# Optimization experiments

Measured on AMD Instinct MI355X. Metric: run time of the kernel, lower is better.

The kernel has to match this reference:

```python
"""Hybrid decoder trunk: interleaved MoBA block-sparse attention / Conformer convolution layers, each followed by a PEER product-key expert channel mixer.

Inputs: x (BATCH, SEQ, D_MODEL) float32 plus learned parameters (see setup_inputs).
Output: (BATCH, SEQ, D_MODEL).
Layer i uses mixer (i mod 2): 0 -> MoBA attention with a shared T5 relative-position bias, 1 -> Conformer convolution module.
Every layer: x += mixer(rmsnorm(x)); x += peer(rmsnorm(x)). Final rmsnorm.
"""
import math
import jax, jax.numpy as jnp
from jax import lax

D_MODEL = 1024
BATCH = 4
SEQ = 8192
DEPTH = 2

N_MIXERS = 2
N_HEADS = 16
HEAD_DIM = D_MODEL // N_HEADS
MOBA_BLOCK = 256
MOBA_TOPK = 3
Q_CHUNK = 64
REL_BUCKETS = 32
REL_MAX_DIST = 128
CONV_WIDTH = 31
PEER_HEADS = 8
PEER_NKEYS = 128
PEER_NEXPERTS = PEER_NKEYS * PEER_NKEYS
PEER_KEY_DIM = 256
PEER_HALF = PEER_KEY_DIM // 2
PEER_TOPK = 16
PEER_CHUNK = 128
EPS = 1e-6
NEG = -1e30


def rmsnorm(x, g):
    xf = x.astype(jnp.float32)
    y = xf * lax.rsqrt(jnp.mean(xf * xf, axis=-1, keepdims=True) + EPS)
    return (y * g.astype(jnp.float32)).astype(x.dtype)


def layernorm(x, g, b):
    xf = x.astype(jnp.float32)
    mu = jnp.mean(xf, axis=-1, keepdims=True)
    var = jnp.mean(jnp.square(xf - mu), axis=-1, keepdims=True)
    y = (xf - mu) * lax.rsqrt(var + EPS)
    return (y * g.astype(jnp.float32) + b.astype(jnp.float32)).astype(x.dtype)


def t5_bucket(dist):
    """dist = q_pos - k_pos (int32); causal T5 bucketing into REL_BUCKETS buckets."""
    max_exact = REL_BUCKETS // 2
    d = jnp.maximum(dist, 0)
    df = jnp.maximum(d, 1).astype(jnp.float32)
    large = max_exact + (jnp.log(df / max_exact) / math.log(REL_MAX_DIST / max_exact)
                         * (REL_BUCKETS - max_exact)).astype(jnp.int32)
    large = jnp.minimum(large, REL_BUCKETS - 1)
    return jnp.where(d < max_exact, d, large)


def moba_attention(h, w_qkv, w_o, rel_bias):
    B, S, D = h.shape
    qkv = h @ w_qkv
    q, k, v = jnp.split(qkv, 3, axis=-1)
    to_heads = lambda t: t.reshape(B, S, N_HEADS, HEAD_DIM).transpose(0, 2, 1, 3)
    q, k, v = to_heads(q), to_heads(k), to_heads(v)
    nb = -(-S // MOBA_BLOCK)
    pad = nb * MOBA_BLOCK - S
    k = jnp.pad(k, ((0, 0), (0, 0), (0, pad), (0, 0)))
    v = jnp.pad(v, ((0, 0), (0, 0), (0, pad), (0, 0)))
    k_blocks = k.reshape(B, N_HEADS, nb, MOBA_BLOCK, HEAD_DIM)
    v_blocks = v.reshape(B, N_HEADS, nb, MOBA_BLOCK, HEAD_DIM)
    k_mean = jnp.mean(k_blocks.astype(jnp.float32), axis=3).astype(k.dtype)
    n_sel = min(MOBA_TOPK, nb)
    scale = HEAD_DIM ** -0.5
    b_ix = jnp.arange(B)[:, None, None, None]
    h_ix = jnp.arange(N_HEADS)[:, None, None, None]
    blk_pos = jnp.arange(MOBA_BLOCK, dtype=jnp.int32)
    n_chunks = S // Q_CHUNK

    def chunk(c):
        q0 = c * Q_CHUNK
        own = q0 // MOBA_BLOCK
        qc = lax.dynamic_slice_in_dim(q, q0, Q_CHUNK, axis=2)
        q_pos = q0 + jnp.arange(Q_CHUNK, dtype=jnp.int32)
        gate = jnp.einsum('bhqd,bhnd->bhqn', qc, k_mean).astype(jnp.float32)
        past = jnp.arange(nb) < own
        gate = jnp.where(past, gate, NEG)
        _, sel = lax.top_k(gate, n_sel)
        sel_valid = sel < own
        k_sel = k_blocks[b_ix, jnp.arange(N_HEADS)[None, :, None, None], sel]
        v_sel = v_blocks[b_ix, jnp.arange(N_HEADS)[None, :, None, None], sel]
        s_sel = jnp.einsum('bhqd,bhqnkd->bhqnk', qc, k_sel).astype(jnp.float32) * scale
        k_pos_sel = sel[..., None] * MOBA_BLOCK + blk_pos
        bucket_sel = t5_bucket(q_pos[None, None, :, None, None] - k_pos_sel)
        bias_sel = rel_bias[h_ix[None], bucket_sel].astype(jnp.float32)
        s_sel = jnp.where(sel_valid[..., None], s_sel + bias_sel, NEG)
        k_own = lax.dynamic_slice_in_dim(k, own * MOBA_BLOCK, MOBA_BLOCK, axis=2)
        v_own = lax.dynamic_slice_in_dim(v, own * MOBA_BLOCK, MOBA_BLOCK, axis=2)
        s_own = jnp.einsum('bhqd,bhkd->bhqk', qc, k_own).astype(jnp.float32) * scale
        dist_own = q_pos[:, None] - (own * MOBA_BLOCK + blk_pos)[None, :]
        bias_own = rel_bias[:, t5_bucket(dist_own)].astype(jnp.float32)
        s_own = jnp.where(dist_own >= 0, s_own + bias_own[None], NEG)
        logits = jnp.concatenate([s_own, s_sel.reshape(B, N_HEADS, Q_CHUNK, n_sel * MOBA_BLOCK)], axis=-1)
        p = jax.nn.softmax(logits, axis=-1)
        p_own = p[..., :MOBA_BLOCK].astype(v.dtype)
        p_sel = p[..., MOBA_BLOCK:].reshape(B, N_HEADS, Q_CHUNK, n_sel, MOBA_BLOCK).astype(v.dtype)
        return (jnp.einsum('bhqk,bhkd->bhqd', p_own, v_own)
                + jnp.einsum('bhqnk,bhqnkd->bhqd', p_sel, v_sel))

    outs = lax.map(chunk, jnp.arange(n_chunks, dtype=jnp.int32))
    o = outs.transpose(1, 0, 3, 2, 4).reshape(B, S, D)
    return o @ w_o


def conformer_conv(h, w_pw1, b_pw1, w_dw, b_dw, ln_g, ln_b, w_pw2, b_pw2):
    a = h @ w_pw1 + b_pw1
    val, gate = jnp.split(a, 2, axis=-1)
    u = val * jax.nn.sigmoid(gate)
    u = lax.conv_general_dilated(u, w_dw[:, None, :], window_strides=(1,),
                                 padding=[(CONV_WIDTH - 1, 0)],
                                 dimension_numbers=('NWC', 'WIO', 'NWC'),
                                 feature_group_count=D_MODEL) + b_dw
    u = jax.nn.silu(layernorm(u, ln_g, ln_b))
    return u @ w_pw2 + b_pw2


def peer(h, w_pq, sub_keys, expert_u, expert_v):
    B, S, D = h.shape
    T = B * S
    xt = h.reshape(T, D)
    q = (xt @ w_pq).reshape(T, PEER_HEADS, 2, PEER_HALF)
    s = jnp.einsum('thcd,hcnd->thcn', q, sub_keys).astype(jnp.float32)
    top_s, top_i = lax.top_k(s, PEER_TOPK)
    cand_s = top_s[:, :, 0, :, None] + top_s[:, :, 1, None, :]
    cand_i = top_i[:, :, 0, :, None] * PEER_NKEYS + top_i[:, :, 1, None, :]
    best_s, best_pos = lax.top_k(cand_s.reshape(T, PEER_HEADS, PEER_TOPK * PEER_TOPK), PEER_TOPK)
    experts = jnp.take_along_axis(cand_i.reshape(T, PEER_HEADS, PEER_TOPK * PEER_TOPK), best_pos, axis=-1)
    gates = jax.nn.softmax(best_s, axis=-1)
    nc = T // PEER_CHUNK

    def chunk(args):
        xc, ec, gc = args
        u = expert_u[ec]
        act = jax.nn.gelu(jnp.einsum('cd,chkd->chk', xc, u))
        w = gc.astype(xc.dtype) * act
        return jnp.einsum('chk,chkd->cd', w, expert_v[ec])

    out = lax.map(chunk, (xt.reshape(nc, PEER_CHUNK, D),
                          experts.reshape(nc, PEER_CHUNK, PEER_HEADS, PEER_TOPK),
                          gates.reshape(nc, PEER_CHUNK, PEER_HEADS, PEER_TOPK)))
    return out.reshape(B, S, D)


def setup_inputs(seed: int = 0) -> dict:
    key = jax.random.key(seed)
    ks = jax.random.split(key, 24)
    n_attn = (DEPTH + 1) // 2
    n_conv = DEPTH // 2
    D = D_MODEL
    nrm = lambda k, shape, s: jax.random.normal(k, shape, jnp.float32) * s
    return {
        "x": nrm(ks[0], (BATCH, SEQ, D), 1.0),
        "rel_bias": nrm(ks[1], (N_HEADS, REL_BUCKETS), 0.2),
        "norm_mix": 1.0 + nrm(ks[2], (DEPTH, D), 0.05),
        "norm_ffn": 1.0 + nrm(ks[3], (DEPTH, D), 0.05),
        "attn_w_qkv": nrm(ks[4], (n_attn, D, 3 * D), D ** -0.5),
        "attn_w_o": nrm(ks[5], (n_attn, D, D), D ** -0.5),
        "conv_w_pw1": nrm(ks[6], (n_conv, D, 2 * D), D ** -0.5),
        "conv_b_pw1": nrm(ks[7], (n_conv, 2 * D), 0.01),
        "conv_w_dw": nrm(ks[8], (n_conv, CONV_WIDTH, D), CONV_WIDTH ** -0.5),
        "conv_b_dw": nrm(ks[9], (n_conv, D), 0.01),
        "conv_ln_g": 1.0 + nrm(ks[10], (n_conv, D), 0.05),
        "conv_ln_b": nrm(ks[11], (n_conv, D), 0.01),
        "conv_w_pw2": nrm(ks[12], (n_conv, D, D), D ** -0.5),
        "conv_b_pw2": nrm(ks[13], (n_conv, D), 0.01),
        "peer_w_q": nrm(ks[14], (DEPTH, D, PEER_HEADS * PEER_KEY_DIM), D ** -0.5),
        "peer_sub_keys": nrm(ks[15], (DEPTH, PEER_HEADS, 2, PEER_NKEYS, PEER_HALF), PEER_HALF ** -0.5),
        "peer_u": nrm(ks[16], (DEPTH, PEER_NEXPERTS, D), D ** -0.5),
        "peer_v": nrm(ks[17], (DEPTH, PEER_NEXPERTS, D), (PEER_HEADS * PEER_TOPK) ** -0.5),
        "norm_final": 1.0 + nrm(ks[18], (D,), 0.05),
    }


def reference(x, rel_bias, norm_mix, norm_ffn, attn_w_qkv, attn_w_o,
              conv_w_pw1, conv_b_pw1, conv_w_dw, conv_b_dw, conv_ln_g, conv_ln_b,
              conv_w_pw2, conv_b_pw2, peer_w_q, peer_sub_keys, peer_u, peer_v, norm_final):
    for i in range(DEPTH):
        h = rmsnorm(x, norm_mix[i])
        j = i // N_MIXERS
        if i % N_MIXERS == 0:
            mix = moba_attention(h, attn_w_qkv[j], attn_w_o[j], rel_bias)
        else:
            mix = conformer_conv(h, conv_w_pw1[j], conv_b_pw1[j], conv_w_dw[j], conv_b_dw[j],
                                 conv_ln_g[j], conv_ln_b[j], conv_w_pw2[j], conv_b_pw2[j])
        x = x + mix
        h = rmsnorm(x, norm_ffn[i])
        x = x + peer(h, peer_w_q[i], peer_sub_keys[i], peer_u[i], peer_v[i])
    return rmsnorm(x, norm_final)
```

## Files before the change

kernel.hip:

```cpp
#include <hip/hip_runtime.h>
#include <hip/hip_cooperative_groups.h>
#include <cstdio>
#include <cstdint>
namespace cg = cooperative_groups;

constexpr int BATCH = 4, SEQ = 8192, DM = 1024, NTOK = BATCH * SEQ;
constexpr int NHEAD = 16, HD = 64, MBLK = 256, NBLK = SEQ / MBLK;
constexpr int CONVW = 31;
constexpr int PH = 8, PNK = 128, PKD = 256, PHALF = 128, PTOPK = 16, NEXP = PNK * PNK;
constexpr float EPS = 1e-6f;
constexpr float LOG2E = 1.4426950408889634f;
constexpr float QSCALE = 0.125f * LOG2E;

constexpr int LDS_WTAB = 163328;
__device__ __forceinline__ int fresh_tid() {
    extern __shared__ __attribute__((aligned(16))) unsigned char lds_base_[];
    const unsigned hw = (unsigned)__builtin_amdgcn_s_getreg((5 << 11) | 4) & 63u;
    const int wv = __builtin_amdgcn_readfirstlane((int)*(volatile __attribute__((address_space(3))) unsigned*)((__attribute__((address_space(3))) unsigned char*)lds_base_ + LDS_WTAB + 4 * hw));
    int ln; asm volatile("v_mbcnt_lo_u32_b32 %0, -1, 0\n\tv_mbcnt_hi_u32_b32 %0, -1, %0" : "=v"(ln));
    int t = (wv << 6) | ln; asm volatile("" : "+v"(t)); return t; }
__device__ __forceinline__ int fresh_zero() { int z = 0; asm volatile("" : "+s"(z)); return z; }
namespace pg8 {
#define PG8_LAS __attribute__((address_space(3)))
typedef unsigned short bf16_t;
// ... 79 lines not shown
        const int row0 = u.pm * BM + wr * 64 + fr;
#pragma unroll
        for (int ai = 0; ai < 2; ++ai)
#pragma unroll
            for (int m = 0; m < 4; ++m) { const int row = row0 + ai * HALF + m * 16; float ss = 0.f;
#pragma unroll
                for (int bj = 0; bj < 2; ++bj) { const int c0 = u.pn * BM + bj * HALF + wc * 32 + 8 * fq; const size_t off = (size_t)row * 1024 + c0;
                    const u32x4 rb = __builtin_nontemporal_load((const u32x4*)(resid + off));
                    f32x4 v0 = acc[ai][bj][m][0] + (f32x4){__uint_as_float(rb.x << 16), __uint_as_float(rb.x & 0xffff0000u), __uint_as_float(rb.y << 16), __uint_as_float(rb.y & 0xffff0000u)};
                    f32x4 v1 = acc[ai][bj][m][1] + (f32x4){__uint_as_float(rb.z << 16), __uint_as_float(rb.z & 0xffff0000u), __uint_as_float(rb.w << 16), __uint_as_float(rb.w & 0xffff0000u)};
                    if (bias) { v0 += *(const f32x4*)(bias + c0); v1 += *(const f32x4*)(bias + c0 + 4); }
                    *(u32x4*)(xb + off) = pack8(v0, v1);
                    { const f32x4 s0 = __builtin_elementwise_min(__builtin_elementwise_max(v0 * 4.0f, (f32x4){-448.f, -448.f, -448.f, -448.f}), (f32x4){448.f, 448.f, 448.f, 448.f}), s1 = __builtin_elementwise_min(__builtin_elementwise_max(v1 * 4.0f, (f32x4){-448.f, -448.f, -448.f, -448.f}), (f32x4){448.f, 448.f, 448.f, 448.f});
                      int p0 = __builtin_amdgcn_cvt_pk_fp8_f32(s0[0], s0[1], 0, false); p0 = __builtin_amdgcn_cvt_pk_fp8_f32(s0[2], s0[3], p0, true);
                      int p1 = __builtin_amdgcn_cvt_pk_fp8_f32(s1[0], s1[1], 0, false); p1 = __builtin_amdgcn_cvt_pk_fp8_f32(s1[2], s1[3], p1, true);
                      u32x2 pp; pp.x = (unsigned)p0; pp.y = (unsigned)p1; *(u32x2*)(x8 + off) = pp; }
                    {
                        float am = fmaxf(fmaxf(fmaxf(fabsf(v0[0]), fabsf(v0[1])), fmaxf(fabsf(v0[2]), fabsf(v0[3]))), fmaxf(fmaxf(fabsf(v1[0]), fabsf(v1[1])), fmaxf(fabsf(v1[2]), fabsf(v1[3]))));
                        am = fmaxf(am, __shfl_xor(am, 16)); am = fmaxf(am, __shfl_xor(am, 32));
                        const float inv = am > 0.f ? 119.0f / am : 0.f; unsigned hh = 0u, ll = 0u;
#pragma unroll
                        for (int i = 0; i < 8; ++i) { const int q8 = (int)rintf((i < 4 ? v0[i & 3] : v1[i & 3]) * inv); const int lo = ((q8 + 8) & 15) - 8; const int hi = (q8 - lo) >> 4;
                            hh |= ((unsigned)hi & 15u) << (4 * i); ll |= ((unsigned)lo & 15u) << (4 * i); }
                        u32x2 qq; qq.x = hh; qq.y = ll; *(u32x2*)(xq + ((size_t)row * 128 + (c0 >> 3)) * 2) = qq;
                        if (fq == 0) xs[(size_t)row * 32 + (c0 >> 5)] = am; }
                    ss += ((v0[0] * v0[0] + v0[1] * v0[1]) + (v0[2] * v0[2] + v0[3] * v0[3])) + ((v1[0] * v1[0] + v1[1] * v1[1]) + (v1[2] * v1[2] + v1[3] * v1[3])); }
                ss += __shfl_xor(ss, 16); ss += __shfl_xor(ss, 32);
                if (fq == 0) slab[(size_t)row * 16 + u.pn * 4 + wc] = ss; }
    }
};

struct EpiScale {
    static constexpr bool PERM = true, AFTER_DRAIN = false;
    bf16_t* O; int ldc; const float* slab; const float* rinv; bool nost = false;
    __device__ __forceinline__ void operator()(const f32x4 (&acc)[2][2][4][2], const Unit& u, int wr, int wc, int fr, int fq) const {
        const int row0 = u.pm * BM + wr * 64 + fr;
#pragma unroll
        for (int ai = 0; ai < 2; ++ai)
#pragma unroll
            for (int m = 0; m < 4; ++m) { const int row = row0 + ai * HALF + m * 16; const float rs = slab ? slab_rinv(slab, row) : (rinv ? rinv[row] : 1.0f);
#pragma unroll
                for (int bj = 0; bj < 2; ++bj) { const int c0 = u.pn * BM + bj * HALF + wc * 32 + 8 * fq;
                    const int cin_ = c0 & 255; const size_t fo = ((((size_t)(row >> 5) * 8 + u.pn) * 2 + (cin_ >> 7)) * 8 + ((cin_ >> 4) & 7)) * 512 + (size_t)((((cin_ >> 3) & 1) * 32 + (row & 31)) * 8);
                    if (!nost || acc[ai][bj][m][0][0] == 123456.0f) *(u32x4*)(O + fo) = pack8(acc[ai][bj][m][0] * rs, acc[ai][bj][m][1] * rs); }
                if (m & 1) asm volatile("" ::: "memory"); }
    }
};

struct EpiGlu {
    static constexpr bool PERM = true, AFTER_DRAIN = false;
    bf16_t* UG; const float* rinv; const float* bias;
    __device__ __forceinline__ void operator()(const f32x4 (&acc)[2][2][4][2], const Unit& u, int wr, int wc, int fr, int fq) const {
        const int row0 = u.pm * BM + wr * 64 + fr; const int cv = u.pn * HALF + wc * 32 + 8 * fq;
        f32x4 bv[2], bg[2];
#pragma unroll
        for (int n = 0; n < 2; ++n) { bv[n] = *(const f32x4*)(bias + cv + 4 * n); bg[n] = *(const f32x4*)(bias + 1024 + cv + 4 * n); }
#pragma unroll
        for (int ai = 0; ai < 2; ++ai)
#pragma unroll
            for (int m = 0; m < 4; ++m) { const int row = row0 + ai * HALF + m * 16; const float rs = slab_rinv(rinv, row); f32x4 o[2];
#pragma unroll
                for (int n = 0; n < 2; ++n) { const f32x4 a = acc[ai][0][m][n] * rs + bv[n], g = acc[ai][1][m][n] * rs + bg[n];
#pragma unroll
                    for (int i = 0; i < 4; ++i) o[n][i] = a[i] * __builtin_amdgcn_rcpf(1.0f + __builtin_amdgcn_exp2f(-1.4426950408889634f * g[i])); }
                *(u32x4*)(UG + (size_t)row * 1024 + cv) = pack8(o[0], o[1]); }
    }
};

template <class Epi, class Sched, bool ALIGN_EPI = false, bool SP2 = false, bool F8 = false>
__device__ __forceinline__ void gemm_phase(PG8_LAS unsigned char* lds, const Gemm g, const Sched& S, const Epi& E) {
    const int tid = fresh_tid(), wid = __builtin_amdgcn_readfirstlane(tid >> 6), lane = tid & 63, wr = wid >> 2, wc = wid & 3, fr = lane & 15, fq = lane >> 4;
    const int K = g.K, nt = K / BK;
    unsigned voffA[2], voffB[2];
#pragma unroll
    for (int i = 0; i < 2; ++i) { int R, C; stage_rc(tid * 16 + i * 8192, R, C); const int Rb = Epi::PERM ? ((R & ~31) + perm32(R & 31)) : R;
        voffA[i] = (unsigned)(R * K + C) * 2u; voffB[i] = (unsigned)(Rb * K + C) * 2u; }
    const size_t kstep = (size_t)(BK * 2);
// ... 236 lines not shown
constexpr size_t WS_TBLQ = 19456;
constexpr int LDS_ATTQ = 163200;
constexpr size_t WS_ATTQ = 18432;
constexpr int LDS_XCC = 163824;
__device__ __forceinline__ XcdInfo xcd_info(const unsigned* census, const unsigned char* lds) {
    const int xcc = (int)*(const unsigned*)(lds + LDS_XCC); XcdInfo xi; xi.rank = (int)*(const unsigned*)(lds + LDS_XCC + 4); xi.idx = 0; xi.nx = 0; xi.nloc = 1;
    for (int j = 0; j < 16; ++j) { const int cj = (int)census[j]; if (cj > 0) { xi.nx++; if (j < xcc) xi.idx++; } if (j == xcc && cj > 0) xi.nloc = cj; }
    return xi;
}

__device__ __forceinline__ void p0_transpose_item(const float* W, int ldw, int K, int N, const float* gain, bf16* WT, int mode, LAS float* scr, int item, int lane) {
    const int nblk = N / 32, kb = item / nblk, nb = item % nblk, k0 = 64 * kb, n0 = 32 * nb;
#pragma unroll 8
    for (int i = 0; i < 32; ++i) { const int kk = 2 * i + (lane >> 5); const float g = gain ? gain[k0 + kk] : 1.0f; scr[kk * 33 + (lane & 31)] = W[(size_t)(k0 + kk) * ldw + n0 + (lane & 31)] * g; }
    asm volatile("s_waitcnt lgkmcnt(0)" ::: "memory");
    const int c = lane & 7;
#pragma unroll
    for (int j = 0; j < 4; ++j) { const int n = (lane >> 3) + 8 * j; const LAS float* s = scr + (8 * c) * 33 + n;
        v4u o; o.x = pk2(s[0 * 33], s[1 * 33]); o.y = pk2(s[2 * 33], s[3 * 33]); o.z = pk2(s[4 * 33], s[5 * 33]); o.w = pk2(s[6 * 33], s[7 * 33]);
        const int nn = n0 + n; const int drow = (mode != 1) ? nn : ((nn < 1024) ? ((nn >> 7) * 256 + (nn & 127)) : ((((nn - 1024) >> 7) * 256) + 128 + (nn & 127)));
        if (mode == 2) { float f[8];
#pragma unroll
            for (int i = 0; i < 8; ++i) f[i] = fminf(fmaxf(s[i * 33] * 64.0f, -448.f), 448.f);
            int p0 = __builtin_amdgcn_cvt_pk_fp8_f32(f[0], f[1], 0, false); p0 = __builtin_amdgcn_cvt_pk_fp8_f32(f[2], f[3], p0, true);
            int p1 = __builtin_amdgcn_cvt_pk_fp8_f32(f[4], f[5], 0, false); p1 = __builtin_amdgcn_cvt_pk_fp8_f32(f[6], f[7], p1, true);
            *(v2u*)((unsigned char*)WT + (size_t)drow * K + k0 + 8 * c) = (v2u){(unsigned)p0, (unsigned)p1}; }
        else *(v4u*)(WT + (size_t)drow * K + k0 + 8 * c) = o; }
    asm volatile("s_waitcnt lgkmcnt(0)" ::: "memory");
}

__device__ __forceinline__ void p0_prologue(const Args& A, LAS unsigned char* lds, int gw, int NGW, int wave, int lane) {
    unsigned char* ws = A.ws;
    LAS float* scr = (LAS float*)(lds + wave * 16384);
    constexpr int I_QK = 16 * 64, I_V = 16 * 32, I_O = 16 * 32, I_P1 = 16 * 64, I_P2 = 16 * 32, I_PQ = 16 * 64;
    constexpr int NITEMS = I_QK + I_V + I_O + I_P1 + I_P2 + 2 * I_PQ;
    for (int it = gw; it < NITEMS; it += NGW) {
        int r = it;
        if (r < I_QK) { p0_transpose_item(A.w_qkv, 3072, 1024, 2048, A.norm_mix, (bf16*)(ws + WS_WQK), 0, scr, r, lane); continue; } r -= I_QK;
        if (r < I_V) { p0_transpose_item(A.w_qkv + 2048, 3072, 1024, 1024, A.norm_mix, (bf16*)(ws + WS_WV), 0, scr, r, lane); continue; } r -= I_V;
        if (r < I_O) { p0_transpose_item(A.w_o, 1024, 1024, 1024, nullptr, (bf16*)(ws + WS_WO), 0, scr, r, lane); continue; } r -= I_O;
        if (r < I_P1) { p0_transpose_item(A.w_pw1, 2048, 1024, 2048, A.norm_mix + 1024, (bf16*)(ws + WS_WPW1), 1, scr, r, lane); continue; } r -= I_P1;
        if (r < I_P2) { p0_transpose_item(A.w_pw2, 1024, 1024, 1024, nullptr, (bf16*)(ws + WS_WPW2), 0, scr, r, lane); continue; } r -= I_P2;
        if (r < I_PQ) { p0_transpose_item(A.w_pq, 2048, 1024, 2048, A.norm_ffn, (bf16*)(ws + WS_WPQ), 2, scr, r, lane); continue; } r -= I_PQ;
        p0_transpose_item(A.w_pq + (size_t)1024 * 2048, 2048, 1024, 2048, A.norm_ffn + 1024, (bf16*)(ws + WS_WPQ + 4 * MiB), 2, scr, r, lane);
    }
    for (int m0 = gw; m0 < NTOK; m0 += 2 * NGW) {
        f32x4 v[2][4]; int ms[2]; ms[0] = m0; ms[1] = (m0 + NGW < NTOK) ? m0 + NGW : m0;
#pragma unroll
        for (int q = 0; q < 2; ++q) { const f32x4* xr = (const f32x4*)(A.x + (size_t)ms[q] * DM) + lane;
#pragma unroll
            for (int j = 0; j < 4; ++j) v[q][j] = xr[64 * j]; }
#pragma unroll
        for (int q = 0; q < 2; ++q) { const int m = ms[q]; float s = 0.f;
#pragma unroll
            for (int j = 0; j < 4; ++j) s += (v[q][j].x * v[q][j].x + v[q][j].y * v[q][j].y) + (v[q][j].z * v[q][j].z + v[q][j].w * v[q][j].w);
            s = wave_sum(s);
            if (lane == 0) ((float*)(ws + WS_RINV0))[m] = 1.0f / sqrtf(s * (1.0f / DM) + EPS);
            v2u* o8 = (v2u*)((bf16*)(ws + WS_R0) + (size_t)m * DM) + lane;
#pragma unroll
            for (int j = 0; j < 4; ++j) { v2u w; w.x = pk2(v[q][j].x, v[q][j].y); w.y = pk2(v[q][j].z, v[q][j].w); o8[64 * j] = w; } }
    }
    const size_t gt = (size_t)gw * 64 + lane, NGT = (size_t)NGW * 64;
    for (size_t i = gt; i < (size_t)2 * PH * 2 * PNK * PHALF / 8; i += NGT) {
        const f32x4 a = *(const f32x4*)(A.sub_keys + i * 8), b = *(const f32x4*)(A.sub_keys + i * 8 + 4);
        v4u o; o.x = pk2(a.x, a.y); o.y = pk2(a.z, a.w); o.z = pk2(b.x, b.y); o.w = pk2(b.z, b.w);
        *(v4u*)((bf16*)(ws + WS_SUBK) + i * 8) = o;
    }
}

__device__ __forceinline__ void convert_table_rows(const Args& A, unsigned char* ws, int r0, int lane) {
    f32x4 a[8][4];
#pragma unroll
    for (int q = 0; q < 8; ++q) { const int rr = r0 + q; const int e = rr & (NEXP - 1), tbl = (rr >> 14) & 1, layer = rr >> 15;
        const float* src = (tbl ? A.peer_v : A.peer_u) + ((size_t)layer * NEXP + e) * DM + lane * 16;
#pragma unroll
        for (int j = 0; j < 4; ++j) a[q][j] = *(const f32x4*)(src + 4 * j); }
#pragma unroll
    for (int q = 0; q < 8; ++q) { const int rr = r0 + q; const int e = rr & (NEXP - 1), tbl = (rr >> 14) & 1, layer = rr >> 15;
        if (!tbl) { const float* gain = A.norm_ffn + layer * 1024 + lane * 16;
#pragma unroll
            for (int j = 0; j < 4; ++j) a[q][j] *= *(const f32x4*)(gain + 4 * j); }
        float scale; v2u o;
        {
            float ss = 0.f;
#pragma unroll
            for (int j = 0; j < 4; ++j) ss += (a[q][j].x * a[q][j].x + a[q][j].y * a[q][j].y) + (a[q][j].z * a[q][j].z + a[q][j].w * a[q][j].w);
            ss = wave_sum(ss); const float rms = sqrtf(ss * (1.0f / 1024.0f));
            scale = rms > 0.f ? 0.35f * rms : 1.0f; const float inv = 1.0f / scale; o.x = 0u; o.y = 0u;
#pragma unroll
            for (int j = 0; j < 4; ++j)
#pragma unroll
                for (int i = 0; i < 4; ++i) { int qv = (int)rintf(a[q][j][i] * inv); qv = qv > 7 ? 7 : (qv < -7 ? -7 : qv); const int k = 4 * j + i;
                    if (k < 8) o.x |= ((unsigned)qv & 15u) << (4 * k); else o.y |= ((unsigned)qv & 15u) << (4 * (k - 8)); }
        }
        *(v2u*)(ws + WS_P8 + ((size_t)((layer * 2 + tbl) * 4 + (lane >> 4)) * NEXP + e) * 128 + (lane & 15) * 8) = o;
        if (lane == 0) ((float*)(ws + WS_PSC))[(layer * 2 + tbl) * NEXP + e] = scale; }
}

__device__ __forceinline__ void kstats_item(const bf16* KB, float* kmean, bf16* kmf, float* knmax, int item, int lane) {
// ... 227 lines not shown
template <int BASE, int TOT> __device__ __forceinline__ void bitonic_merge16_desc(int (&v)[TOT]) {
#pragma unroll
    for (int j = 8; j > 0; j >>= 1)
#pragma unroll
        for (int i = 0; i < 16; ++i) { const int l = i ^ j; if (l > i) { const int a = v[BASE + i], b = v[BASE + l]; v[BASE + i] = imax(a, b); v[BASE + l] = imin(a, b); } }
}
template <int BX, int BY, int TOT> __device__ __forceinline__ void merge_top16(int (&v)[TOT]) {
#pragma unroll
    for (int i = 0; i < 16; ++i) v[BX + i] = imax(v[BX + i], v[BY + 15 - i]);
    bitonic_merge16_desc<BX, TOT>(v);
}
__device__ __forceinline__ void cross_half_top16(int (&v)[16]) {
    int p[16];
#pragma unroll
    for (int i = 0; i < 16; ++i) p[i] = __shfl_xor(v[i], 32);
#pragma unroll
    for (int i = 0; i < 16; ++i) v[i] = imax(v[i], p[15 - i]);
    bitonic_merge16_desc<0, 16>(v);
}

constexpr int TBL_WGS = 8;
constexpr int TK_KEYS = 0  , TK_SCR = 65536  ;

__device__ __forceinline__ void topk_stage_keys(unsigned char* lds, const bf16* subk_h, int tid) {
    for (int p = tid; p < 4096; p += NTHREADS) { const int c = p >> 11, n = (p >> 4) & 127, d8 = p & 15; const v4u w = *(const v4u*)(subk_h + (size_t)p * 8);
        *(v4u*)(lds + TK_KEYS + (((c * 4 + (n >> 5)) * 8 + (d8 >> 1)) * 1024 + ((d8 & 1) * 32 + (n & 31)) * 16)) = w; }
}

__device__ __forceinline__ void topk_wave(unsigned char* lds, const bf16* PQ, const float* slab, unsigned short* EXPO, float* GATE, int tok0, int h, int wave, int lane) {
    const int r = lane & 31, hh = lane >> 5; const int tok = tok0 + r;
    int keys[2][16];
#pragma unroll
    for (int c = 0; c < 2; ++c) {
        bf16x8 qf[8];
        const bf16* qfr = PQ + ((((size_t)(tok0 >> 5) * 8 + h) * 2 + c) * 8) * 512 + lane * 8;
#pragma unroll
        for (int ks = 0; ks < 8; ++ks) qf[ks] = *(const bf16x8*)(qfr + ks * 512);
        int v[64];
#pragma unroll
        for (int nt = 0; nt < 4; ++nt) { f32x16 sa = {};
#pragma unroll
            for (int ks = 0; ks < 8; ++ks) { const bf16x8 kf = *(const bf16x8*)(lds + TK_KEYS + ((c * 4 + nt) * 8 + ks) * 1024 + lane * 16); sa = __builtin_amdgcn_mfma_f32_32x32x16_bf16(kf, qf[ks], sa, 0, 0, 0); }
#pragma unroll
            for (int i = 0; i < 16; ++i) { const int n = nt * 32 + (i & 3) + 8 * (i >> 2) + 4 * hh; v[nt * 16 + i] = (ord_key(sa[i]) & ~127) | (127 - n); } }
        sort16_desc<0, 64>(v); sort16_desc<16, 64>(v); sort16_desc<32, 64>(v); sort16_desc<48, 64>(v);
        merge_top16<0, 16, 64>(v); merge_top16<32, 48, 64>(v); merge_top16<0, 32, 64>(v);
        int t16[16];
#pragma unroll
        for (int i = 0; i < 16; ++i) t16[i] = v[i];
        cross_half_top16(t16);
#pragma unroll
        for (int i = 0; i < 16; ++i) keys[c][i] = t16[i];
    }
    float fa[16], fb[16];
#pragma unroll
    for (int i = 0; i < 16; ++i) { fa[i] = ord_val(keys[0][i] & ~127); fb[i] = ord_val(keys[1][i] & ~127); }
    int cv[32];
    cv[0] = (ord_key(hh ? (fa[2] + fb[1]) : (fa[0] + fb[0])) & ~255) | (hh ? 222 : 255);
    cv[1] = (ord_key(hh ? (fa[2] + fb[2]) : (fa[0] + fb[1])) & ~255) | (hh ? 221 : 254);
    cv[2] = (ord_key(hh ? (fa[2] + fb[3]) : (fa[0] + fb[2])) & ~255) | (hh ? 220 : 253);
    cv[3] = (ord_key(hh ? (fa[2] + fb[4]) : (fa[0] + fb[3])) & ~255) | (hh ? 219 : 252);
    cv[4] = (ord_key(hh ? (fa[3] + fb[0]) : (fa[0] + fb[4])) & ~255) | (hh ? 207 : 251);
    cv[5] = (ord_key(hh ? (fa[3] + fb[1]) : (fa[0] + fb[5])) & ~255) | (hh ? 206 : 250);
    cv[6] = (ord_key(hh ? (fa[3] + fb[2]) : (fa[0] + fb[6])) & ~255) | (hh ? 205 : 249);
    cv[7] = (ord_key(hh ? (fa[3] + fb[3]) : (fa[0] + fb[7])) & ~255) | (hh ? 204 : 248);
    cv[8] = (ord_key(hh ? (fa[4] + fb[0]) : (fa[0] + fb[8])) & ~255) | (hh ? 191 : 247);
    cv[9] = (ord_key(hh ? (fa[4] + fb[1]) : (fa[0] + fb[9])) & ~255) | (hh ? 190 : 246);
    cv[10] = (ord_key(hh ? (fa[4] + fb[2]) : (fa[0] + fb[10])) & ~255) | (hh ? 189 : 245);
    cv[11] = (ord_key(hh ? (fa[5] + fb[0]) : (fa[0] + fb[11])) & ~255) | (hh ? 175 : 244);
    cv[12] = (ord_key(hh ? (fa[5] + fb[1]) : (fa[0] + fb[12])) & ~255) | (hh ? 174 : 243);
    cv[13] = (ord_key(hh ? (fa[6] + fb[0]) : (fa[0] + fb[13])) & ~255) | (hh ? 159 : 242);
    cv[14] = (ord_key(hh ? (fa[6] + fb[1]) : (fa[0] + fb[14])) & ~255) | (hh ? 158 : 241);
    cv[15] = (ord_key(hh ? (fa[7] + fb[0]) : (fa[0] + fb[15])) & ~255) | (hh ? 143 : 240);
    cv[16] = (ord_key(hh ? (fa[7] + fb[1]) : (fa[1] + fb[0])) & ~255) | (hh ? 142 : 239);
    cv[17] = (ord_key(hh ? (fa[8] + fb[0]) : (fa[1] + fb[1])) & ~255) | (hh ? 127 : 238);
    cv[18] = (ord_key(hh ? (fa[9] + fb[0]) : (fa[1] + fb[2])) & ~255) | (hh ? 111 : 237);
    cv[19] = (ord_key(hh ? (fa[10] + fb[0]) : (fa[1] + fb[3])) & ~255) | (hh ? 95 : 236);
// ... 341 lines not shown
    GRID_BAR();
    if (PHASE_HI < 2) return;
    REP(3) { PH_BEGIN const XcdInfo xi = xcd_info((const unsigned*)(ws + WS_CENSUS), lds);
      const int nbh = (64 - xi.idx + xi.nx - 1) / xi.nx;
      unsigned* ctr = (unsigned*)(ws + WS_ATTQ) + 16 * xi.idx;
      if (xi.rank < TBL_WGS) {
        for (;;) {
          if (tid == 0) *(volatile unsigned*)(lds + LDS_ATTQ) = __hip_atomic_fetch_add((unsigned*)(ws + WS_TBLQ), 1u, __ATOMIC_RELAXED, __HIP_MEMORY_SCOPE_AGENT);
          __syncthreads();
          const int ch = (int)*(volatile unsigned*)(lds + LDS_ATTQ);
          __syncthreads();
          if (ch >= 4 * NEXP / 64) break;
          convert_table_rows(A, ws, ch * 64 + wave * 8, lane);
        }
      }
      for (;;) {
        if (tid == 0) *(volatile unsigned*)(lds + LDS_ATTQ) = __hip_atomic_fetch_add(ctr, 1u, __ATOMIC_RELAXED, __HIP_MEMORY_SCOPE_AGENT);
        __syncthreads();
        const int q = __builtin_amdgcn_readfirstlane((int)*(volatile unsigned*)(lds + LDS_ATTQ));
        if (q >= nbh * 32) break;
        const int sidx = q >> 5, pos = q & 31; const int bh = xi.idx + sidx * xi.nx; const int own = 31 - pos;
        attn_unit(A, ws, lds, bh >> 4, bh & 15, own, tid, wave, lane);
      } }
    GRID_BAR();
    if (PHASE_HI < 3) return;
    REP(4) { PH_BEGIN pg8::Gemm g{(bf16*)(ws + WS_S2), (const bf16*)(ws + WS_WO), NTOK, 1024, 1024}; pg8::StaticOrder S; S.init(NTOK, 1024, G, bx);
      pg8::EpiRes E{(const bf16*)(ws + WS_R0), (bf16*)(ws + WS_R1), (unsigned*)(ws + WS_XQ), (float*)(ws + WS_XS), (float*)(ws + WS_SLAB1), nullptr, ws + WS_X8};
      pg8::gemm_phase<pg8::EpiRes, pg8::StaticOrder, true, true>(lds3, g, S, E); }
    GRID_BAR();
    if (PHASE_HI < 4) return;
#pragma unroll 1
    for (int layer = 0; layer < 2; ++layer) {
        REP(5) { PH_BEGIN pg8::Gemm g{(bf16*)(ws + WS_X8), (const bf16*)(ws + WS_WPQ + (size_t)layer * 4 * MiB), NTOK, 2048, 512};      pg8::StaticOrder S; S.init(NTOK, 2048, G, bx);
          pg8::EpiScale E{(bf16*)(ws + WS_R2), 2048, nullptr, nullptr, (DUPMODE == 3) && rep_ == 0};
          pg8::gemm_phase<pg8::EpiScale, pg8::StaticOrder, true, true, true>(lds3, g, S, E); }
        GRID_BAR();
        if (PHASE_HI < 5) return;
        REP(6) { PH_BEGIN const int h = bx & 7;
          topk_stage_keys(lds, (const bf16*)(ws + WS_SUBK) + (size_t)layer * (PH * 2 * PNK * PHALF) + (size_t)h * (2 * PNK * PHALF), tid);
          __syncthreads();
          for (int tt = bx >> 3; tt < NTOK / 256; tt += G >> 3) topk_wave(lds, (const bf16*)(ws + WS_R2), (const float*)(ws + (layer == 0 ? WS_SLAB1 : WS_SLAB3)), (unsigned short*)(ws + WS_EXP), (float*)(ws + WS_GATE), tt * 256 + wave * 32, h, wave, lane);
          __syncthreads(); }
        GRID_BAR();
        if (PHASE_HI < 6) return;
        REP(7) { PH_BEGIN const XcdInfo xi = xcd_info((const unsigned*)(ws + WS_CENSUS), lds);
          peer_u_pass(ws + WS_P8 + (size_t)(layer * 2 + 0) * PSL * NEXP * 128, (const unsigned short*)(ws + WS_EXP), (const unsigned*)(ws + WS_XQ), (const float*)(ws + WS_XS), (bf16*)(ws + WS_R2), xi, wave, lane); }
        GRID_BAR();
        REP(8) { PH_BEGIN peer_w_pass((const bf16*)(ws + WS_R2), (const unsigned short*)(ws + WS_EXP), (const float*)(ws + WS_GATE), (unsigned*)(ws + WS_WQ), (float*)(ws + WS_WSC), (const float*)(ws + (layer == 0 ? WS_SLAB1 : WS_SLAB3)),
                               (const float*)(ws + WS_PSC) + (layer * 2 + 0) * NEXP, (const float*)(ws + WS_PSC) + (layer * 2 + 1) * NEXP, gw, NGW, lane); }
        GRID_BAR();
#if (DUPMASK >> 23) & 1
        for (int k_ = 0; k_ < 10; ++k_) GRID_BAR();
#endif
        REP(9) { PH_BEGIN const XcdInfo xi = xcd_info((const unsigned*)(ws + WS_CENSUS), lds);
          const unsigned char* V8 = ws + WS_P8 + (size_t)(layer * 2 + 1) * PSL * NEXP * 128;
          if (DUPMODE >= 12 && DUPMODE <= 13) probe_gather<(DUPMODE >= 12 && DUPMODE <= 13) ? DUPMODE - 10 : 2>(V8, (const unsigned short*)(ws + WS_EXP), (float*)(ws + WS_END), xi, wave, lane);
          if (DUPMODE == 1 || DUPMODE == 2) peer_v_pass<DUPMODE>(V8, (const unsigned short*)(ws + WS_EXP), (const unsigned*)(ws + WS_WQ), (const float*)(ws + WS_WSC), (const bf16*)(ws + WS_R1), (bf16*)(ws + WS_S2), (float*)(ws + WS_SLAB2), xi, wave, lane);
          peer_v_pass<0>(V8, (const unsigned short*)(ws + WS_EXP), (const unsigned*)(ws + WS_WQ), (const float*)(ws + WS_WSC), (const bf16*)(ws + WS_R1), (bf16*)(ws + WS_S2), (float*)(ws + WS_SLAB2), xi, wave, lane); }
        if (layer == 1) { GRID_BAR(); REP(13) { PH_BEGIN final_norm_pass((const bf16*)(ws + WS_S2), A.out, (const float*)(ws + WS_SLAB2), A.norm_final, gw, NGW, lane); } }
        if (layer == 1) break;
        GRID_BAR();
        if (PHASE_HI < 7) return;
        REP(10) { PH_BEGIN pg8::Gemm g{(bf16*)(ws + WS_S2), (const bf16*)(ws + WS_WPW1), NTOK, 2048, 1024}; pg8::StaticOrder S; S.init(NTOK, 2048, G, bx);
          pg8::EpiGlu E{(bf16*)(ws + WS_R1), (const float*)(ws + WS_SLAB2), A.b_pw1};
          pg8::gemm_phase<pg8::EpiGlu, pg8::StaticOrder, true, true>(lds3, g, S, E); }
        GRID_BAR();
        if (PHASE_HI < 8) return;
        REP(11) { PH_BEGIN conv_phase(lds, (const bf16*)(ws + WS_R1), (bf16*)(ws + WS_R0), A.w_dw, A.b_dw, A.ln_g, A.ln_b, bx, G, wave, lane); }
        GRID_BAR();
        if (PHASE_HI < 9) return;
        REP(12) { PH_BEGIN pg8::Gemm g{(bf16*)(ws + WS_R0), (const bf16*)(ws + WS_WPW2), NTOK, 1024, 1024}; pg8::StaticOrder S; S.init(NTOK, 1024, G, bx);
          pg8::EpiRes E{(const bf16*)(ws + WS_S2), (bf16*)(ws + WS_R1), (unsigned*)(ws + WS_XQ), (float*)(ws + WS_XS), (float*)(ws + WS_SLAB3), A.b_pw2, ws + WS_X8};
          pg8::gemm_phase<pg8::EpiRes, pg8::StaticOrder, true, true>(lds3, g, S, E); }
// ... 28 lines not shown
```

Before: 2.135 ms.

## Fold PEER sub-keys into query projection weights to skip per-token key scoring

Precomputes W_q·subkeysᵀ in the prologue, using split-bf16 MFMA for near-fp32 accuracy, and stores it as fp8 GEMM weights. The PEER query GEMM then produces sub-key scores directly, written as fp16. The top-k stage no longer stages keys into LDS or runs per-token MFMA score products; it reads the scores and sorts them. The GEMM output width is unchanged (128 keys vs 128 dims per half), so the folded product's precision under fp8 and fp16 rounding is the main risk.

```diff
diff --git a/kernel.hip b/kernel.hip
--- a/kernel.hip
+++ b/kernel.hip
@@ -135,7 +135,7 @@
 
 struct EpiScale {
     static constexpr bool PERM = true, AFTER_DRAIN = false;
-    bf16_t* O; int ldc; const float* slab; const float* rinv; bool nost = false;
+    bf16_t* O; int ldc; const float* slab; const float* rinv; bool nost = false; bool f16out = false;
     __device__ __forceinline__ void operator()(const f32x4 (&acc)[2][2][4][2], const Unit& u, int wr, int wc, int fr, int fq) const {
         const int row0 = u.pm * BM + wr * 64 + fr;
 #pragma unroll
@@ -145,7 +145,10 @@
 #pragma unroll
                 for (int bj = 0; bj < 2; ++bj) { const int c0 = u.pn * BM + bj * HALF + wc * 32 + 8 * fq;
                     const int cin_ = c0 & 255; const size_t fo = ((((size_t)(row >> 5) * 8 + u.pn) * 2 + (cin_ >> 7)) * 8 + ((cin_ >> 4) & 7)) * 512 + (size_t)((((cin_ >> 3) & 1) * 32 + (row & 31)) * 8);
-                    if (!nost || acc[ai][bj][m][0][0] == 123456.0f) *(u32x4*)(O + fo) = pack8(acc[ai][bj][m][0] * rs, acc[ai][bj][m][1] * rs); }
+                    if (f16out) { const f32x4 a_ = acc[ai][bj][m][0] * rs, b_ = acc[ai][bj][m][1] * rs; u32x4 w_;
+                        w_.x = __builtin_bit_cast(unsigned, __builtin_amdgcn_cvt_pkrtz(a_[0], a_[1])); w_.y = __builtin_bit_cast(unsigned, __builtin_amdgcn_cvt_pkrtz(a_[2], a_[3]));
+                        w_.z = __builtin_bit_cast(unsigned, __builtin_amdgcn_cvt_pkrtz(b_[0], b_[1])); w_.w = __builtin_bit_cast(unsigned, __builtin_amdgcn_cvt_pkrtz(b_[2], b_[3])); *(u32x4*)(O + fo) = w_; }
+                    else if (!nost || acc[ai][bj][m][0][0] == 123456.0f) *(u32x4*)(O + fo) = pack8(acc[ai][bj][m][0] * rs, acc[ai][bj][m][1] * rs); }
                 if (m & 1) asm volatile("" ::: "memory"); }
     }
 };
@@ -448,17 +451,15 @@
 __device__ __forceinline__ void p0_prologue(const Args& A, LAS unsigned char* lds, int gw, int NGW, int wave, int lane) {
     unsigned char* ws = A.ws;
     LAS float* scr = (LAS float*)(lds + wave * 16384);
-    constexpr int I_QK = 16 * 64, I_V = 16 * 32, I_O = 16 * 32, I_P1 = 16 * 64, I_P2 = 16 * 32, I_PQ = 16 * 64;
-    constexpr int NITEMS = I_QK + I_V + I_O + I_P1 + I_P2 + 2 * I_PQ;
+    constexpr int I_QK = 16 * 64, I_V = 16 * 32, I_O = 16 * 32, I_P1 = 16 * 64, I_P2 = 16 * 32;
+    constexpr int NITEMS = I_QK + I_V + I_O + I_P1 + I_P2;
     for (int it = gw; it < NITEMS; it += NGW) {
         int r = it;
         if (r < I_QK) { p0_transpose_item(A.w_qkv, 3072, 1024, 2048, A.norm_mix, (bf16*)(ws + WS_WQK), 0, scr, r, lane); continue; } r -= I_QK;
         if (r < I_V) { p0_transpose_item(A.w_qkv + 2048, 3072, 1024, 1024, A.norm_mix, (bf16*)(ws + WS_WV), 0, scr, r, lane); continue; } r -= I_V;
         if (r < I_O) { p0_transpose_item(A.w_o, 1024, 1024, 1024, nullptr, (bf16*)(ws + WS_WO), 0, scr, r, lane); continue; } r -= I_O;
         if (r < I_P1) { p0_transpose_item(A.w_pw1, 2048, 1024, 2048, A.norm_mix + 1024, (bf16*)(ws + WS_WPW1), 1, scr, r, lane); continue; } r -= I_P1;
-        if (r < I_P2) { p0_transpose_item(A.w_pw2, 1024, 1024, 1024, nullptr, (bf16*)(ws + WS_WPW2), 0, scr, r, lane); continue; } r -= I_P2;
-        if (r < I_PQ) { p0_transpose_item(A.w_pq, 2048, 1024, 2048, A.norm_ffn, (bf16*)(ws + WS_WPQ), 2, scr, r, lane); continue; } r -= I_PQ;
-        p0_transpose_item(A.w_pq + (size_t)1024 * 2048, 2048, 1024, 2048, A.norm_ffn + 1024, (bf16*)(ws + WS_WPQ + 4 * MiB), 2, scr, r, lane);
+        p0_transpose_item(A.w_pw2, 1024, 1024, 1024, nullptr, (bf16*)(ws + WS_WPW2), 0, scr, r, lane);
     }
     for (int m0 = gw; m0 < NTOK; m0 += 2 * NGW) {
         f32x4 v[2][4]; int ms[2]; ms[0] = m0; ms[1] = (m0 + NGW < NTOK) ? m0 + NGW : m0;
@@ -476,11 +477,31 @@
 #pragma unroll
             for (int j = 0; j < 4; ++j) { v2u w; w.x = pk2(v[q][j].x, v[q][j].y); w.y = pk2(v[q][j].z, v[q][j].w); o8[64 * j] = w; } }
     }
-    const size_t gt = (size_t)gw * 64 + lane, NGT = (size_t)NGW * 64;
-    for (size_t i = gt; i < (size_t)2 * PH * 2 * PNK * PHALF / 8; i += NGT) {
-        const f32x4 a = *(const f32x4*)(A.sub_keys + i * 8), b = *(const f32x4*)(A.sub_keys + i * 8 + 4);
-        v4u o; o.x = pk2(a.x, a.y); o.y = pk2(a.z, a.w); o.z = pk2(b.x, b.y); o.w = pk2(b.z, b.w);
-        *(v4u*)((bf16*)(ws + WS_SUBK) + i * 8) = o;
+    for (int wu = gw; wu < 4096; wu += NGW) {
+        const int xt = wu & 31, nt = (wu >> 5) & 3, c = (wu >> 7) & 1, h = (wu >> 8) & 7, layer = wu >> 11;
+        const int m = lane & 31, hh = lane >> 5;
+        const float* ap = A.w_pq + ((size_t)layer * 1024 + 32 * xt + m) * 2048 + h * 256 + c * 128 + 8 * hh;
+        const float* kp = A.sub_keys + ((((size_t)layer * PH + h) * 2 + c) * PNK + 32 * nt + m) * PHALF + 8 * hh;
+        const float gsc_ = A.norm_ffn[layer * 1024 + 32 * xt + m] * 64.0f;
+        f32x16 sa = {};
+#pragma unroll 2
+        for (int ks = 0; ks < 8; ++ks) {
+            const f32x4 a0 = *(const f32x4*)(ap + 16 * ks) * gsc_, a1 = *(const f32x4*)(ap + 16 * ks + 4) * gsc_, k0 = *(const f32x4*)(kp + 16 * ks), k1 = *(const f32x4*)(kp + 16 * ks + 4);
+            v4u ah, al, kh, kl;
+            ah.x = cvtpk(a0.x, a0.y); ah.y = cvtpk(a0.z, a0.w); ah.z = cvtpk(a1.x, a1.y); ah.w = cvtpk(a1.z, a1.w);
+            al.x = cvtpk(a0.x - bflo(ah.x), a0.y - bfhi(ah.x)); al.y = cvtpk(a0.z - bflo(ah.y), a0.w - bfhi(ah.y)); al.z = cvtpk(a1.x - bflo(ah.z), a1.y - bfhi(ah.z)); al.w = cvtpk(a1.z - bflo(ah.w), a1.w - bfhi(ah.w));
+            kh.x = cvtpk(k0.x, k0.y); kh.y = cvtpk(k0.z, k0.w); kh.z = cvtpk(k1.x, k1.y); kh.w = cvtpk(k1.z, k1.w);
+            kl.x = cvtpk(k0.x - bflo(kh.x), k0.y - bfhi(kh.x)); kl.y = cvtpk(k0.z - bflo(kh.y), k0.w - bfhi(kh.y)); kl.z = cvtpk(k1.x - bflo(kh.z), k1.y - bfhi(kh.z)); kl.w = cvtpk(k1.z - bflo(kh.w), k1.w - bfhi(kh.w));
+            const bf16x8 fah = __builtin_bit_cast(bf16x8, ah), fal = __builtin_bit_cast(bf16x8, al), fkh = __builtin_bit_cast(bf16x8, kh), fkl = __builtin_bit_cast(bf16x8, kl);
+            sa = __builtin_amdgcn_mfma_f32_32x32x16_bf16(fah, fkh, sa, 0, 0, 0); sa = __builtin_amdgcn_mfma_f32_32x32x16_bf16(fah, fkl, sa, 0, 0, 0); sa = __builtin_amdgcn_mfma_f32_32x32x16_bf16(fal, fkh, sa, 0, 0, 0);
+        }
+        unsigned char* dst = ws + WS_WPQ + (size_t)layer * 4 * MiB + (size_t)(h * 256 + c * 128 + 32 * nt + m) * 1024 + 32 * xt + 4 * hh;
+#pragma unroll
+        for (int q4 = 0; q4 < 4; ++q4) { float f[4];
+#pragma unroll
+            for (int i = 0; i < 4; ++i) f[i] = fminf(fmaxf(sa[4 * q4 + i], -448.f), 448.f);
+            int p = __builtin_amdgcn_cvt_pk_fp8_f32(f[0], f[1], 0, false); p = __builtin_amdgcn_cvt_pk_fp8_f32(f[2], f[3], p, true);
+            *(unsigned*)(dst + 8 * q4) = (unsigned)p; }
     }
 }
 
@@ -774,17 +795,16 @@
     int keys[2][16];
 #pragma unroll
     for (int c = 0; c < 2; ++c) {
-        bf16x8 qf[8];
-        const bf16* qfr = PQ + ((((size_t)(tok0 >> 5) * 8 + h) * 2 + c) * 8) * 512 + lane * 8;
-#pragma unroll
-        for (int ks = 0; ks < 8; ++ks) qf[ks] = *(const bf16x8*)(qfr + ks * 512);
+        const _Float16* sfr = (const _Float16*)PQ + ((((size_t)(tok0 >> 5) * 8 + h) * 2 + c) * 8) * 512 + lane * 8;
+        typedef _Float16 h8_t __attribute__((ext_vector_type(8)));
+        h8_t sc8[8];
+#pragma unroll
+        for (int ks = 0; ks < 8; ++ks) sc8[ks] = *(const h8_t*)(sfr + ks * 512);
         int v[64];
 #pragma unroll
-        for (int nt = 0; nt < 4; ++nt) { f32x16 sa = {};
-#pragma unroll
-            for (int ks = 0; ks < 8; ++ks) { const bf16x8 kf = *(const bf16x8*)(lds + TK_KEYS + ((c * 4 + nt) * 8 + ks) * 1024 + lane * 16); sa = __builtin_amdgcn_mfma_f32_32x32x16_bf16(kf, qf[ks], sa, 0, 0, 0); }
-#pragma unroll
-            for (int i = 0; i < 16; ++i) { const int n = nt * 32 + (i & 3) + 8 * (i >> 2) + 4 * hh; v[nt * 16 + i] = (ord_key(sa[i]) & ~127) | (127 - n); } }
+        for (int ks = 0; ks < 8; ++ks)
+#pragma unroll
+            for (int e_ = 0; e_ < 8; ++e_) { const int n = 16 * ks + 8 * hh + e_; v[8 * ks + e_] = (ord_key((float)sc8[ks][e_]) & ~127) | (127 - n); }
         sort16_desc<0, 64>(v); sort16_desc<16, 64>(v); sort16_desc<32, 64>(v); sort16_desc<48, 64>(v);
         merge_top16<0, 16, 64>(v); merge_top16<32, 48, 64>(v); merge_top16<0, 32, 64>(v);
         int t16[16];
@@ -1192,13 +1212,11 @@
 #pragma unroll 1
     for (int layer = 0; layer < 2; ++layer) {
         REP(5) { PH_BEGIN pg8::Gemm g{(bf16*)(ws + WS_X8), (const bf16*)(ws + WS_WPQ + (size_t)layer * 4 * MiB), NTOK, 2048, 512};      pg8::StaticOrder S; S.init(NTOK, 2048, G, bx);
-          pg8::EpiScale E{(bf16*)(ws + WS_R2), 2048, nullptr, nullptr, (DUPMODE == 3) && rep_ == 0};
+          pg8::EpiScale E{(bf16*)(ws + WS_R2), 2048, nullptr, nullptr, false, true};
           pg8::gemm_phase<pg8::EpiScale, pg8::StaticOrder, true, true, true>(lds3, g, S, E); }
         GRID_BAR();
         if (PHASE_HI < 5) return;
         REP(6) { PH_BEGIN const int h = bx & 7;
-          topk_stage_keys(lds, (const bf16*)(ws + WS_SUBK) + (size_t)layer * (PH * 2 * PNK * PHALF) + (size_t)h * (2 * PNK * PHALF), tid);
-          __syncthreads();
           for (int tt = bx >> 3; tt < NTOK / 256; tt += G >> 3) topk_wave(lds, (const bf16*)(ws + WS_R2), (const float*)(ws + (layer == 0 ? WS_SLAB1 : WS_SLAB3)), (unsigned short*)(ws + WS_EXP), (float*)(ws + WS_GATE), tt * 256 + wave * 32, h, wave, lane);
           __syncthreads(); }
         GRID_BAR();
```

After: 2.112 ms. About the same (-1.1%).
